# Kernel tuning notes

Hardware: AMD Instinct MI355X
Metric: run time of the kernel (lower is better)

The kernel has to match this reference:

```python
"""Hybrid decoder block: adaLN-conditioned macaron SwiGLU FFNs around a parallel, gate-merged pair of token mixers (chunkwise multi-scale retention and differential attention with ALiBi), followed by a final RMSNorm.

Inputs:  x (BATCH, SEQ, D_MODEL) float32, c (BATCH, D_MODEL) float32 conditioning vector, plus per-layer parameters stacked on a leading DEPTH axis.
Output:  (BATCH, SEQ, D_MODEL).
"""
import math
import jax, jax.numpy as jnp
from jax import lax

D_MODEL = 1024
BATCH = 8
SEQ = 2048
DEPTH = 1

RET_HEADS = 4
RET_QK_DIM = D_MODEL // RET_HEADS
RET_V_DIM = 2 * RET_QK_DIM
RET_CHUNK = 128
DIFF_HEAD_DIM = 64
DIFF_HEADS = D_MODEL // (2 * DIFF_HEAD_DIM)
DIFF_V_DIM = 2 * DIFF_HEAD_DIM
Q_BLOCK = 128
D_FF = 2816
N_BRANCH = 2
N_SUB = 3
N_MOD = 3
EPS = 1e-6

RET_QK_W = RET_HEADS * RET_QK_DIM
RET_V_W = RET_HEADS * RET_V_DIM
DIFF_QK_W = DIFF_HEADS * 2 * DIFF_HEAD_DIM
DIFF_V_W = DIFF_HEADS * DIFF_V_DIM
GATE_W = N_BRANCH * D_MODEL
IN_W = 2 * RET_QK_W + 2 * RET_V_W + 2 * DIFF_QK_W + DIFF_V_W + GATE_W
SPLIT_POINTS = (
    RET_QK_W,
    2 * RET_QK_W,
    2 * RET_QK_W + RET_V_W,
    2 * RET_QK_W + 2 * RET_V_W,
    2 * RET_QK_W + 2 * RET_V_W + DIFF_QK_W,
    2 * RET_QK_W + 2 * RET_V_W + 2 * DIFF_QK_W,
    2 * RET_QK_W + 2 * RET_V_W + 2 * DIFF_QK_W + DIFF_V_W,
)


def lambda_init(layer_idx):
    return 0.8 - 0.6 * math.exp(-0.3 * layer_idx)


def rmsnorm(x, g):
    xf = x.astype(jnp.float32)
    y = xf * lax.rsqrt(jnp.mean(xf * xf, axis=-1, keepdims=True) + EPS)
    return (y * g.astype(jnp.float32)).astype(x.dtype)


def modulate(x, g, shift, scale):
    return rmsnorm(x, g) * (1 + scale[:, None, :]) + shift[:, None, :]


def swiglu(h, w_in, w_out):
    a, b = jnp.split(h @ w_in, 2, axis=-1)
    return (jax.nn.silu(a) * b) @ w_out


def retention_chunkwise(q, k, v):
    """Causal multi-scale retention, chunkwise-recurrent form.
    q, k: (B, S, H, dk); v: (B, S, H, dv), float32. Returns (B, S, H, dv)."""
    B, S, H, dk = q.shape
    dv = v.shape[-1]
    C = RET_CHUNK
    N = S // C
    log_g = jnp.log1p(-jnp.exp2(-5.0 - jnp.arange(H, dtype=jnp.float32)))
    pos = jnp.arange(C, dtype=jnp.float32)
    rel = pos[:, None] - pos[None, :]
    decay_intra = jnp.where(rel[None] >= 0,
                            jnp.exp(jnp.maximum(rel, 0.0)[None] * log_g[:, None, None]),
                            0.0)
    xi = jnp.exp((pos + 1.0)[None, :] * log_g[:, None])[..., None]
    zeta = jnp.exp((C - 1.0 - pos)[None, :] * log_g[:, None])[..., None]
    g_chunk = jnp.exp(C * log_g)[:, None, None]

    def to_chunks(t):
        return t.reshape(B, N, C, H, t.shape[-1]).transpose(1, 0, 3, 2, 4)

    def step(R, inp):
        qc, kc, vc = inp
        intra = jnp.einsum('bhcd,bhsd->bhcs', qc, kc) * decay_intra
        o = (jnp.einsum('bhcs,bhse->bhce', intra, vc)
             + jnp.einsum('bhcd,bhde->bhce', qc, R) * xi)
        R = R * g_chunk + jnp.einsum('bhsd,bhse->bhde', kc * zeta, vc)
        return R, o

    R0 = jnp.zeros((B, H, dk, dv), jnp.float32)
    _, o = lax.scan(step, R0, (to_chunks(q), to_chunks(k), to_chunks(v)))
    return o.transpose(1, 0, 3, 2, 4).reshape(B, S, H, dv)


def diff_attention(q, k, v, lam):
    """Causal differential attention with ALiBi, swept over 128-query blocks.
    q, k: (B, H, 2, S, dh) float32; v: (B, H, S, dv) float32. Returns (B, S, H, dv)."""
    B, H, _, S, dh = q.shape
    dv = v.shape[-1]
    nb = S // Q_BLOCK
    scale = dh ** -0.5
    slopes = jnp.exp2(-8.0 * (jnp.arange(H, dtype=jnp.float32) + 1.0) / H)
    kpos = jnp.arange(S)

    def block(i):
        start = i * Q_BLOCK
        qb = lax.dynamic_slice_in_dim(q, start, Q_BLOCK, axis=3)
        qpos = start + jnp.arange(Q_BLOCK)
        dist = (qpos[:, None] - kpos[None, :]).astype(jnp.float32)
        bias = -slopes[:, None, None] * dist
        s = jnp.einsum('bhmqd,bhmkd->bhmqk', qb, k) * scale + bias[None, :, None]
        s = jnp.where(dist >= 0, s, -jnp.inf)
        p = jax.nn.softmax(s, axis=-1)
        a = p[:, :, 0] - lam * p[:, :, 1]
        return jnp.einsum('bhqk,bhkd->bhqd', a, v)

    o = lax.map(block, jnp.arange(nb))
    return o.transpose(1, 0, 3, 2, 4).reshape(B, S, H, dv)


def setup_inputs(seed: int = 0) -> dict:
    key = jax.random.key(seed)
    ks = jax.random.split(key, 18)
    L, D, F = DEPTH, D_MODEL, D_FF
    nrm = lambda k, shape, fan_in: jax.random.normal(k, shape, jnp.float32) * fan_in ** -0.5
    return {
        "x": jax.random.normal(ks[0], (BATCH, SEQ, D), jnp.float32),
        "c": jax.random.normal(ks[1], (BATCH, D), jnp.float32),
        "w_cond": nrm(ks[2], (L, D, N_SUB * N_MOD * D), D),
        "b_cond": 0.01 * jax.random.normal(ks[3], (L, N_SUB * N_MOD * D), jnp.float32),
        "g_norm": 1.0 + 0.02 * jax.random.normal(ks[4], (L, N_SUB, D), jnp.float32),
        "w_ffn1_in": nrm(ks[5], (L, D, 2 * F), D),
        "w_ffn1_out": nrm(ks[6], (L, F, D), F),
        "w_in": nrm(ks[7], (L, D, IN_W), D),
        "w_ret_out": nrm(ks[8], (L, RET_V_W, D), RET_V_W),
        "diff_lambda": 0.1 * jax.random.normal(ks[9], (L, 4, DIFF_HEAD_DIM), jnp.float32),
        "diff_subln": 1.0 + 0.02 * jax.random.normal(ks[10], (L, DIFF_V_DIM), jnp.float32),
        "w_diff_out": nrm(ks[11], (L, DIFF_V_W, D), DIFF_V_W),
        "w_out": nrm(ks[12], (L, D, D), D),
        "w_ffn2_in": nrm(ks[13], (L, D, 2 * F), D),
        "w_ffn2_out": nrm(ks[14], (L, F, D), F),
        "g_final": 1.0 + 0.02 * jax.random.normal(ks[15], (D,), jnp.float32),
    }


def reference(x, c, w_cond, b_cond, g_norm, w_ffn1_in, w_ffn1_out, w_in, w_ret_out,
              diff_lambda, diff_subln, w_diff_out, w_out, w_ffn2_in, w_ffn2_out, g_final):
    B, S, D = x.shape
    c_act = jax.nn.silu(c)
    for l in range(DEPTH):
        mod = (c_act @ w_cond[l] + b_cond[l]).reshape(B, N_SUB, N_MOD, D)

        h = modulate(x, g_norm[l, 0], mod[:, 0, 0], mod[:, 0, 1])
        x = x + 0.5 * mod[:, 0, 2][:, None, :] * swiglu(h, w_ffn1_in[l], w_ffn1_out[l])

        h = modulate(x, g_norm[l, 1], mod[:, 1, 0], mod[:, 1, 1])
        rq, rk, rv, rg, dq, dk_, dv_, gates = jnp.split(h @ w_in[l], SPLIT_POINTS, axis=-1)

        f32 = jnp.float32
        rq = rq.reshape(B, S, RET_HEADS, RET_QK_DIM).astype(f32)
        rk = rk.reshape(B, S, RET_HEADS, RET_QK_DIM).astype(f32) * RET_QK_DIM ** -0.5
        rv = rv.reshape(B, S, RET_HEADS, RET_V_DIM).astype(f32)
        ro = retention_chunkwise(rq, rk, rv)
        mu = jnp.mean(ro, axis=-1, keepdims=True)
        var = jnp.mean(jnp.square(ro - mu), axis=-1, keepdims=True)
        ro = ((ro - mu) * lax.rsqrt(var + EPS)).reshape(B, S, RET_V_W).astype(x.dtype)
        y_ret = (jax.nn.silu(rg) * ro) @ w_ret_out[l]

        lam_init = lambda_init(l)
        lp = diff_lambda[l].astype(f32)
        lam = jnp.exp(jnp.sum(lp[0] * lp[1])) - jnp.exp(jnp.sum(lp[2] * lp[3])) + lam_init
        dq = dq.reshape(B, S, DIFF_HEADS, 2, DIFF_HEAD_DIM).transpose(0, 2, 3, 1, 4).astype(f32)
        dk_ = dk_.reshape(B, S, DIFF_HEADS, 2, DIFF_HEAD_DIM).transpose(0, 2, 3, 1, 4).astype(f32)
        dv_ = dv_.reshape(B, S, DIFF_HEADS, DIFF_V_DIM).transpose(0, 2, 1, 3).astype(f32)
        do = diff_attention(dq, dk_, dv_, lam)
        do = rmsnorm(do, diff_subln[l]) * (1.0 - lam_init)
        y_diff = do.reshape(B, S, DIFF_V_W).astype(x.dtype) @ w_diff_out[l]

        gates = jax.nn.sigmoid(gates.reshape(B, S, N_BRANCH, D))
        y = gates[:, :, 0] * y_ret + gates[:, :, 1] * y_diff
        x = x + mod[:, 1, 2][:, None, :] * (y @ w_out[l])

        h = modulate(x, g_norm[l, 2], mod[:, 2, 0], mod[:, 2, 1])
        x = x + 0.5 * mod[:, 2, 2][:, None, :] * swiglu(h, w_ffn2_in[l], w_ffn2_out[l])

    return rmsnorm(x, g_final)
```

## Files before the change

kernel.hip:

```cpp
#include <hip/hip_runtime.h>
#include <hip/hip_cooperative_groups.h>
#include <cstdio>
#include <cstdint>
namespace cg = cooperative_groups;

#define LAS __attribute__((address_space(3)))
#define DI __device__ __forceinline__
typedef unsigned short bf16_t;
typedef short bf16x8 __attribute__((ext_vector_type(8)));
typedef float f32x4 __attribute__((ext_vector_type(4)));
typedef float f32x16 __attribute__((ext_vector_type(16)));
typedef unsigned u32x4 __attribute__((ext_vector_type(4)));
typedef unsigned u32x2 __attribute__((ext_vector_type(2)));
typedef short s16x4 __attribute__((ext_vector_type(4)));

constexpr int D = 1024, SEQ = 2048, NB = 8, M = NB * SEQ, FF = 2816, INW = 11264, NMOD = 9216;
constexpr int GB = 4, MG = GB * SEQ;
constexpr int C_RQ = 0, C_RK = 1024, C_RV = 2048, C_RG = 4096, C_DQ = 6144, C_DK = 7168, C_DV = 8192, C_GT = 9216;
constexpr float EPS = 1e-6f;
constexpr size_t MiB = 1u << 20;
constexpr size_t WS_CTL = 0, WS_BAR = 16384, CTL_ZERO = 65536, WS_MOD = 65536, WS_W1I = 1 * MiB, WS_W1O = 12 * MiB, WS_WIN = 18 * MiB, WS_WRO = 40 * MiB, WS_WDO = 44 * MiB, WS_WO = 46 * MiB,
                 WS_H = 48 * MiB, WS_BIG = 80 * MiB, WS_END = 256 * MiB;
constexpr int LDS_BYTES = 131072 + 256;

DI unsigned cvt_pk_bf16(float lo, float hi) { unsigned r; asm volatile("v_cvt_pk_bf16_f32 %0, %1, %2" : "=v"(r) : "v"(lo), "v"(hi)); return r; }
DI float bf_lo(unsigned w) { return __uint_as_float(w << 16); }
DI float bf_hi(unsigned w) { return __uint_as_float(w & 0xffff0000u); }
DI float sigmoidf_(float x) { return __builtin_amdgcn_rcpf(1.f + __expf(-x)); }
DI float siluf_(float x) { return x * sigmoidf_(x); }
DI int olane() { int l = __builtin_amdgcn_mbcnt_hi(~0u, __builtin_amdgcn_mbcnt_lo(~0u, 0u)); asm volatile("" : "+v"(l)); return l; }
DI float wave_sum(float v) {
    int l = __builtin_amdgcn_mbcnt_hi(~0u, __builtin_amdgcn_mbcnt_lo(~0u, 0u)); asm volatile("" : "+v"(l));
#pragma unroll
    for (int o = 1; o < 64; o <<= 1) v += __uint_as_float(__builtin_amdgcn_ds_bpermute((l ^ o) << 2, __float_as_uint(v)));
    return v;
}
DI float xhalf_sum(float v) { auto rr = __builtin_amdgcn_permlane32_swap(__float_as_uint(v), __float_as_uint(v), false, false); return __uint_as_float(rr[0]) + __uint_as_float(rr[1]); }
DI float xhalf_max(float v) { auto rr = __builtin_amdgcn_permlane32_swap(__float_as_uint(v), __float_as_uint(v), false, false); return fmaxf(__uint_as_float(rr[0]), __uint_as_float(rr[1])); }

namespace pg8 {
constexpr int BM = 256, BK = 64, HALF = 128, HTB = HALF * BK * 2, STAGE_BYTES = 8 * HTB, NXCD = 8, WGM = 8;
__host__ __device__ __forceinline__ int lds_byte(int r, int c) { const int st = (r >> 4) * 2 + (c >> 5), rr = r & 15, cc = c & 31, ob = rr * 64 + cc * 2; return st * 1024 + (ob ^ (((ob >> 9) & 1) << 5)); }
__host__ __device__ __forceinline__ void stage_rc(int b, int& R, int& C) { const int st = b / 1024, sb = b % 1024, swz = sb ^ (((sb >> 9) & 1) << 5); R = (st >> 1) * 16 + swz / 64; C = (st & 1) * 32 + (swz % 64) / 2; }
__host__ __device__ __forceinline__ int perm32(int rho) { const int n = rho >> 4, i = rho & 15; return 8 * (i >> 2) + 4 * n + (i & 3); }

struct Unit { int pm, pn; };
struct Gemm { const bf16_t* A; const bf16_t* Bt; int M, N, K, lda, ldb; };

struct StaticOrder {
    int nM, nN, nwg, G, c;
    __host__ __device__ void init(int M_, int N_, int G_, int c_) { nM = M_ / BM; nN = N_ / BM; nwg = nM * nN; G = G_; c = c_; }
    __host__ __device__ bool next(int i, Unit& u) const {
        const long L = (long)i * G + c; if (L >= nwg) return false;
        int wgid = (int)L; { const int q = nwg / NXCD, r = nwg % NXCD, xcd = wgid % NXCD, off = wgid / NXCD; wgid = (xcd < r ? xcd * (q + 1) : r * (q + 1) + (xcd - r) * q) + off; }
        const int nig = WGM * nN, gid = wgid / nig, fm = gid * WGM, gsz = (nM - fm) < WGM ? (nM - fm) : WGM;
        u.pm = fm + ((wgid % nig) % gsz); u.pn = (wgid % nig) / gsz; return true;
    }
};


struct EpiSwiglu {
    static constexpr bool PERM = true;
    bf16_t* U; int ldc;
    DI void operator()(const f32x4 (&acc)[2][2][4][2], const Unit& u, int wr, int wc, int fr, int fq) const {
        const int row0 = u.pm * BM + wr * 64 + fr, col0 = u.pn * 128 + wc * 32 + 8 * fq;
#pragma unroll
        for (int ai = 0; ai < 2; ++ai)
#pragma unroll
            for (int m = 0; m < 4; ++m) {
                bf16_t* rowp = U + (size_t)(row0 + ai * HALF + m * 16) * ldc + col0;
                const f32x4 a0 = acc[ai][0][m][0], a1 = acc[ai][0][m][1], b0 = acc[ai][1][m][0], b1 = acc[ai][1][m][1];
                float v[8];
#pragma unroll
                for (int i = 0; i < 4; ++i) { v[i] = siluf_(a0[i]) * b0[i]; v[4 + i] = siluf_(a1[i]) * b1[i]; }
                u32x4 w; w.x = cvt_pk_bf16(v[0], v[1]); w.y = cvt_pk_bf16(v[2], v[3]); w.z = cvt_pk_bf16(v[4], v[5]); w.w = cvt_pk_bf16(v[6], v[7]);
                *(u32x4*)rowp = w;
            }
    }
};
struct EpiResid {
    static constexpr bool PERM = false;
    const float* base; float* out; const float* gate; float coef; int b0;
    DI void operator()(const f32x4 (&acc)[2][2][4][2], const Unit& u, int wr, int wc, int fr, int fq) const {
        const int row0 = u.pm * BM + wr * 64 + fr, col0 = u.pn * BM + wc * 32 + 4 * fq;
        const float* gp = gate + (size_t)(b0 + (u.pm >> 3)) * NMOD + col0;
        f32x4 gv[2][2];
#pragma unroll
        for (int bj = 0; bj < 2; ++bj)
#pragma unroll
            for (int n = 0; n < 2; ++n) gv[bj][n] = *(const f32x4*)(gp + bj * HALF + n * 16) * coef;
#pragma unroll
        for (int ai = 0; ai < 2; ++ai)
#pragma unroll
            for (int m = 0; m < 4; ++m) {
                const size_t off = (size_t)(row0 + ai * HALF + m * 16) * D + col0;
#pragma unroll
                for (int bj = 0; bj < 2; ++bj)
#pragma unroll
                    for (int n = 0; n < 2; ++n) { const f32x4 x = *(const f32x4*)(base + off + bj * HALF + n * 16); *(f32x4*)(out + off + bj * HALF + n * 16) = x + gv[bj][n] * acc[ai][bj][m][n]; }
            }
    }
};
struct EpiProj {
    static constexpr bool PERM = true;
    bf16_t* P;
    DI void operator()(const f32x4 (&acc)[2][2][4][2], const Unit& u, int wr, int wc, int fr, int fq) const {
        const int row0 = u.pm * BM + wr * 64 + fr, col0 = u.pn * BM + wc * 32 + 8 * fq;
        const int t = u.pn >> 2; const int act = (t == 1) ? 1 : ((t == 4 || t == 5) ? 2 : ((t >= 9) ? 3 : 0));
#pragma unroll
        for (int ai = 0; ai < 2; ++ai)
#pragma unroll
            for (int m = 0; m < 4; ++m) {
                bf16_t* rowp = P + (size_t)(row0 + ai * HALF + m * 16) * INW + col0;
#pragma unroll
                for (int bj = 0; bj < 2; ++bj) {
                    f32x4 v0 = acc[ai][bj][m][0], v1 = acc[ai][bj][m][1];
                    if (act == 1) { v0 = v0 * 0.0625f; v1 = v1 * 0.0625f; }
                    else if (act == 2) {
#pragma unroll
                        for (int i = 0; i < 4; ++i) { v0[i] = siluf_(v0[i]); v1[i] = siluf_(v1[i]); } }
                    else if (act == 3) {
#pragma unroll
                        for (int i = 0; i < 4; ++i) { v0[i] = sigmoidf_(v0[i]); v1[i] = sigmoidf_(v1[i]); } }
                    u32x4 w; w.x = cvt_pk_bf16(v0[0], v0[1]); w.y = cvt_pk_bf16(v0[2], v0[3]); w.z = cvt_pk_bf16(v1[0], v1[1]); w.w = cvt_pk_bf16(v1[2], v1[3]);
                    *(u32x4*)(rowp + bj * HALF) = w;
                }
            }
    }
};
struct EpiY {
    static constexpr bool PERM = true;
    bf16_t* P; int gcol; int add;
    DI void operator()(const f32x4 (&acc)[2][2][4][2], const Unit& u, int wr, int wc, int fr, int fq) const {
        const int row0 = u.pm * BM + wr * 64 + fr, col0 = u.pn * BM + wc * 32 + 8 * fq;
#pragma unroll
        for (int ai = 0; ai < 2; ++ai)
#pragma unroll
            for (int m = 0; m < 4; ++m) {
                bf16_t* rowp = P + (size_t)(row0 + ai * HALF + m * 16) * INW + col0;
#pragma unroll
                for (int bj = 0; bj < 2; ++bj) {
                    const f32x4 v0 = acc[ai][bj][m][0], v1 = acc[ai][bj][m][1];
                    const u32x4 g = *(const u32x4*)(rowp + gcol + bj * HALF);
                    float o[8];
                    o[0] = bf_lo(g.x) * v0[0]; o[1] = bf_hi(g.x) * v0[1]; o[2] = bf_lo(g.y) * v0[2]; o[3] = bf_hi(g.y) * v0[3];
                    o[4] = bf_lo(g.z) * v1[0]; o[5] = bf_hi(g.z) * v1[1]; o[6] = bf_lo(g.w) * v1[2]; o[7] = bf_hi(g.w) * v1[3];
                    if (add) { const u32x4 y = *(const u32x4*)(rowp + bj * HALF);
                        o[0] += bf_lo(y.x); o[1] += bf_hi(y.x); o[2] += bf_lo(y.y); o[3] += bf_hi(y.y); o[4] += bf_lo(y.z); o[5] += bf_hi(y.z); o[6] += bf_lo(y.w); o[7] += bf_hi(y.w); }
                    u32x4 w; w.x = cvt_pk_bf16(o[0], o[1]); w.y = cvt_pk_bf16(o[2], o[3]); w.z = cvt_pk_bf16(o[4], o[5]); w.w = cvt_pk_bf16(o[6], o[7]);
                    *(u32x4*)(rowp + bj * HALF) = w;
                }
            }
    }
};

template <class Epi, class Sched>
DI void gemm_phase(LAS unsigned char* lds, const Gemm g, const Sched& S, const Epi& E, const int wid) {
    const int lane = olane(), tid = wid * 64 + lane, wr = wid >> 2, wc = wid & 3, fr = lane & 15, fq = lane >> 4;
    const int K = g.K, nt = K / BK;
    unsigned voffA[2], voffB[2];
#pragma unroll
    for (int i = 0; i < 2; ++i) { int R, C; stage_rc(tid * 16 + i * 8192, R, C); const int Rb = Epi::PERM ? ((R & ~31) + perm32(R & 31)) : R;
        voffA[i] = (unsigned)(R * g.lda + C) * 2u; voffB[i] = (unsigned)(Rb * g.ldb + C) * 2u; }
    const size_t kstep = (size_t)(BK * 2);
    const size_t hsA = (size_t)HALF * g.lda * 2, hsB = (size_t)HALF * g.ldb * 2;
    const size_t tsA = 2 * hsA, tsB = 2 * hsB;
    const unsigned ldsw = (unsigned)wid * 1024u;
    const int aoff = lds_byte(wr * 64 + fr, fq * 8), boff = lds_byte(wc * 32 + fr, fq * 8);
#define PG8_SA(b, h) (((b) * 2 + (h)) * HTB)
#define PG8_SB(b, h) ((4 + (b) * 2 + (h)) * HTB)
// ... 48 lines not shown
#pragma unroll
        for (int a = 0; a < 2; ++a)
#pragma unroll
            for (int b = 0; b < 2; ++b)
#pragma unroll
                for (int m = 0; m < 4; ++m)
#pragma unroll
                    for (int n = 0; n < 2; ++n) acc[a][b][m][n] = (f32x4){0.f, 0.f, 0.f, 0.f};
        cur = nxt; cA = nA; cB = nB; ++ui;
        if (wr == 1) PG8_BAR;
    }
    PG8_WAIT_V(0);
    PG8_BAR;
#undef PG8_SA
#undef PG8_SB
#undef PG8_STAGE
#undef PG8_LDA
#undef PG8_LDB
#undef PG8_MMA
#undef PG8_WAIT_V
#undef PG8_WAIT_L
#undef PG8_BAR
#undef PG8_SCHED
}
}

namespace att {
typedef short v4i16_t __attribute__((ext_vector_type(4)));
DI int fsw(int row) { return ((row & 3) << 2) | ((row >> 2) & 3); }
DI s16x4 vtr(LAS const unsigned char* p) { return __builtin_bit_cast(s16x4, __builtin_amdgcn_ds_read_tr16_b64_v4i16((LAS v4i16_t*)p)); }
DI void dma16(const void* g, LAS unsigned char* l) { __builtin_amdgcn_global_load_lds((const unsigned*)g, (LAS unsigned*)l, 16, 0, 0); }
#define MFMA32(a, b, c) __builtin_amdgcn_mfma_f32_32x32x16_bf16((a), (b), (c), 0, 0, 0)
DI bf16x8 pack8(const f32x16& x, int s8) {
    u32x4 p; p.x = cvt_pk_bf16(x[s8 + 0], x[s8 + 1]); p.y = cvt_pk_bf16(x[s8 + 2], x[s8 + 3]); p.z = cvt_pk_bf16(x[s8 + 4], x[s8 + 5]); p.w = cvt_pk_bf16(x[s8 + 6], x[s8 + 7]);
    return __builtin_bit_cast(bf16x8, p);
}
#define WAITV0() asm volatile("s_waitcnt vmcnt(0)" ::: "memory")

DI void diff_unit(LAS unsigned char* lds, bf16_t* P, int b, int head, int qb, float lam, const float* subln, const int wid) {
    const int lane = olane(), r = lane & 31, h = lane >> 5;
    const int mp = wid >> 2, qg = wid & 3, q0 = 128 * qb + 32 * qg, iq = q0 + r;
    bf16_t* rowb = P + (size_t)b * SEQ * INW;
    bf16x8 qf[4];
    { const bf16_t* qp = rowb + (size_t)iq * INW + C_DQ + head * 128 + mp * 64 + 8 * h;
#pragma unroll
      for (int ks = 0; ks < 4; ++ks) qf[ks] = *(const bf16x8*)(qp + 16 * ks); }
    const int NT = 2 * (qb + 1);
    unsigned koff[2], voff[2];
#pragma unroll
    for (int i = 0; i < 2; ++i) { const int L = wid * 2 + i, row = 4 * L + (lane >> 4), p = lane & 15, ch = p ^ fsw(row);
        koff[i] = (unsigned)(row * INW + C_DK + head * 128 + ch * 8) * 2u; voff[i] = (unsigned)(row * INW + C_DV + head * 128 + ch * 8) * 2u; }
    const char* gb = (const char*)rowb;
    const float slope = __builtin_amdgcn_exp2f(-(float)(head + 1));
    const float c1 = 0.125f * 1.4426950408889634f, c2 = slope * 1.4426950408889634f;
    const int fr_ = fsw(r);
    int kadr[4];
#pragma unroll
    for (int ks = 0; ks < 4; ++ks) kadr[ks] = 256 * r + 16 * ((8 * mp + 2 * ks + h) ^ fr_);
    const int i16 = lane & 15, q4 = i16 >> 2, p4 = i16 & 3, gg = (lane >> 4) & 1;
    int vlow[2], ebx[4];
#pragma unroll
    for (int jh = 0; jh < 2; ++jh) vlow[jh] = 256 * (8 * jh + 4 * h + q4) + 16 * ((2 * gg + (p4 >> 1)) ^ (2 * jh + h)) + 8 * (p4 & 1);
#pragma unroll
    for (int eb = 0; eb < 4; ++eb) ebx[eb] = 64 * (eb ^ q4);
    f32x16 o[4];
#pragma unroll
    for (int eb = 0; eb < 4; ++eb) o[eb] = (f32x16){};
    float mrun = -1e30f, lrun = 0.f;
#define DIFF_DMA(t, bi) do { const char* src_ = gb + (size_t)(t) * 64 * INW * 2; _Pragma("unroll") for (int i_ = 0; i_ < 2; ++i_) { \
        dma16(src_ + koff[i_], lds + (bi) * 32768 + (wid * 2 + i_) * 1024); dma16(src_ + voff[i_], lds + (bi) * 32768 + 16384 + (wid * 2 + i_) * 1024); } } while (0)
    DIFF_DMA(0, 0);
    for (int t = 0; t < NT; ++t) {
        WAITV0(); __syncthreads();
        if (t + 1 < NT) DIFF_DMA(t + 1, (t + 1) & 1);
        if (64 * t <= q0 + 31) {
            LAS const unsigned char* Kb = lds + (t & 1) * 32768; LAS const unsigned char* Vb = Kb + 16384;
            f32x16 st[2];
#pragma unroll
            for (int kb = 0; kb < 2; ++kb) { st[kb] = (f32x16){};
#pragma unroll
                for (int ks = 0; ks < 4; ++ks) { const bf16x8 kf = *(const LAS bf16x8*)(Kb + kb * 8192 + kadr[ks]); st[kb] = MFMA32(kf, qf[ks], st[kb]); } }
            const float base = (float)(64 * t + 4 * h - iq) * c2;
            const int lim = iq - 64 * t - 4 * h;
            const bool msk = (64 * t + 63 > q0);
            float mx = -1e30f;
#pragma unroll
            for (int kb = 0; kb < 2; ++kb)
#pragma unroll
                for (int i = 0; i < 16; ++i) { const int jrel = 32 * kb + (i & 3) + 8 * (i >> 2);
                    float s = st[kb][i] * c1 + (base + c2 * (float)jrel);
                    if (msk && jrel > lim) s = -INFINITY;
                    st[kb][i] = s; mx = fmaxf(mx, s); }
            mx = xhalf_max(mx);
            const float mnew = fmaxf(mrun, mx), alpha = __builtin_amdgcn_exp2f(mrun - mnew);
            mrun = mnew;
            float ls = 0.f;
#pragma unroll
            for (int kb = 0; kb < 2; ++kb)
#pragma unroll
                for (int i = 0; i < 16; ++i) { const float p = __builtin_amdgcn_exp2f(st[kb][i] - mnew); st[kb][i] = p; ls += p; }
            lrun = lrun * alpha + ls;
#pragma unroll
            for (int eb = 0; eb < 4; ++eb) o[eb] = o[eb] * alpha;
            bf16x8 pf[4];
#pragma unroll
            for (int s = 0; s < 4; ++s) pf[s] = pack8(st[s >> 1], 8 * (s & 1));
#pragma unroll
            for (int s = 0; s < 4; ++s)
#pragma unroll
                for (int eb = 0; eb < 4; ++eb) {
                    const s16x4 lo = vtr(Vb + vlow[0] + ebx[eb] + 4096 * s), hi = vtr(Vb + vlow[1] + ebx[eb] + 4096 * s);
                    const bf16x8 vf = __builtin_shufflevector(lo, hi, 0, 1, 2, 3, 4, 5, 6, 7);
                    o[eb] = MFMA32(vf, pf[s], o[eb]);
                }
        }
    }
#undef DIFF_DMA
    { const float lt = xhalf_sum(lrun), inv = 1.f / lt;
#pragma unroll
      for (int eb = 0; eb < 4; ++eb) o[eb] = o[eb] * inv; }
    __syncthreads();
    LAS float* X = (LAS float*)(lds + qg * 16384);
    if (mp == 1) {
#pragma unroll
        for (int eb = 0; eb < 4; ++eb)
#pragma unroll
            for (int i = 0; i < 16; ++i) X[(eb * 16 + i) * 64 + lane] = o[eb][i];
    }
    __syncthreads();
    if (mp == 0) {
        float ss = 0.f;
#pragma unroll
        for (int eb = 0; eb < 4; ++eb)
#pragma unroll
            for (int i = 0; i < 16; ++i) { const float d = o[eb][i] - lam * X[(eb * 16 + i) * 64 + lane]; o[eb][i] = d; ss += d * d; }
        ss = xhalf_sum(ss);
        const float rs = __builtin_amdgcn_rsqf(ss * (1.f / 128.f) + EPS) * 0.8f;
        bf16_t* op = rowb + (size_t)iq * INW + C_DQ + head * 128 + 4 * h;
#pragma unroll
        for (int eb = 0; eb < 4; ++eb)
#pragma unroll
            for (int g4 = 0; g4 < 4; ++g4) { const int e = 32 * eb + 8 * g4; const f32x4 w = *(const f32x4*)(subln + e + 4 * h);
                u32x2 v; v.x = cvt_pk_bf16(o[eb][4 * g4 + 0] * rs * w[0], o[eb][4 * g4 + 1] * rs * w[1]); v.y = cvt_pk_bf16(o[eb][4 * g4 + 2] * rs * w[2], o[eb][4 * g4 + 3] * rs * w[3]);
                *(u32x2*)(op + e) = v; }
    }
    __syncthreads();
}

DI void ret_unit(LAS unsigned char* lds, bf16_t* P, int b, int head, int qb, const int wid) {
    const int lane = olane(), r = lane & 31, h = lane >> 5;
    const int hh = wid >> 2, qg = wid & 3, q0 = 128 * qb + 32 * qg, iq = q0 + r;
    bf16_t* rowb = P + (size_t)b * SEQ * INW;
    bf16x8 qf[8];
    { const bf16_t* qp = rowb + (size_t)iq * INW + C_RQ + head * 256 + 128 * hh + 8 * h;
#pragma unroll
      for (int ks = 0; ks < 8; ++ks) qf[ks] = *(const bf16x8*)(qp + 16 * ks); }
    const int NT = 4 * (qb + 1);
    unsigned goff[6];
#pragma unroll
    for (int i = 0; i < 6; ++i) { const int L = wid * 6 + i;
        if (L < 16) { const int row = 2 * L + (lane >> 5), pos = lane & 31, ch = (pos & 16) + ((pos & 15) ^ fsw(row)); goff[i] = (unsigned)(row * INW + C_RK + head * 256 + ch * 8) * 2u; }
        else { const int row = L - 16, ch = (lane & 48) + ((lane & 15) ^ fsw(row)); goff[i] = (unsigned)(row * INW + C_RV + head * 512 + ch * 8) * 2u; } }
    const char* gb = (const char*)rowb;
    const float lg = __builtin_amdgcn_logf(1.f - __builtin_amdgcn_exp2f(-5.f - (float)head));
    const int fr_ = fsw(r);
    const int i16 = lane & 15, q4 = i16 >> 2, p4 = i16 & 3, gg = (lane >> 4) & 1;
    int vlow[2], ebx[4];
#pragma unroll
    for (int jh = 0; jh < 2; ++jh) vlow[jh] = 1024 * (8 * jh + 4 * h + q4) + 16 * ((2 * gg + (p4 >> 1)) ^ (2 * jh + h)) + 8 * (p4 & 1) + 512 * hh;
#pragma unroll
    for (int e3 = 0; e3 < 4; ++e3) ebx[e3] = 64 * (e3 ^ q4);
    LAS float* XS = (LAS float*)(lds + 98304 + wid * 4096) + lane;
    LAS const float* XP = (LAS const float*)(lds + 98304 + (wid ^ 4) * 4096) + lane;
    f32x16 o[8];
#pragma unroll
    for (int eb = 0; eb < 8; ++eb) o[eb] = (f32x16){};
#define RET_DMA(t, bi) do { const char* src_ = gb + (size_t)(t) * 32 * INW * 2; _Pragma("unroll") for (int i_ = 0; i_ < 6; ++i_) dma16(src_ + goff[i_], lds + (bi) * 49152 + (wid * 6 + i_) * 1024); } while (0)
    RET_DMA(0, 0);
    for (int t = 0; t < NT; ++t) {
        WAITV0(); __syncthreads();
        if (t + 1 < NT) RET_DMA(t + 1, (t + 1) & 1);
        const bool live = (32 * t <= q0 + 31);
        LAS const unsigned char* Kb = lds + (t & 1) * 49152; LAS const unsigned char* Vb = Kb + 16384;
        f32x16 st = (f32x16){};
        if (live) {
#pragma unroll
            for (int ks = 0; ks < 8; ++ks) { const bf16x8 kf = *(const LAS bf16x8*)(Kb + 512 * r + 256 * hh + 16 * ((2 * ks + h) ^ fr_)); st = MFMA32(kf, qf[ks], st); }
#pragma unroll
            for (int i = 0; i < 16; ++i) XS[i * 64] = st[i];
        }
        __syncthreads();
        if (live) {
#pragma unroll
            for (int i = 0; i < 16; ++i) st[i] += XP[i * 64];
            const float dist0 = (float)(iq - 32 * t - 4 * h);
            const bool msk = (32 * t + 31 > q0);
#pragma unroll
            for (int i = 0; i < 16; ++i) { const float d = dist0 - (float)((i & 3) + 8 * (i >> 2));
                float p = st[i] * __builtin_amdgcn_exp2f(lg * d);
                if (msk && d < 0.f) p = 0.f;
                st[i] = p; }
            bf16x8 pf[2];
            pf[0] = pack8(st, 0); pf[1] = pack8(st, 8);
#pragma unroll
            for (int s = 0; s < 2; ++s)
#pragma unroll
                for (int eb = 0; eb < 8; ++eb) {
                    const int co = 256 * (eb >> 2) + 16384 * s;
                    const s16x4 lo = vtr(Vb + vlow[0] + ebx[eb & 3] + co), hi = vtr(Vb + vlow[1] + ebx[eb & 3] + co);
                    const bf16x8 vf = __builtin_shufflevector(lo, hi, 0, 1, 2, 3, 4, 5, 6, 7);
                    o[eb] = MFMA32(vf, pf[s], o[eb]);
                }
        }
    }
#undef RET_DMA
    float s1 = 0.f, s2 = 0.f;
#pragma unroll
    for (int eb = 0; eb < 8; ++eb)
#pragma unroll
        for (int i = 0; i < 16; ++i) { const float v = o[eb][i]; s1 += v; s2 += v * v; }
    s1 = xhalf_sum(s1); s2 = xhalf_sum(s2);
    __syncthreads();
    LAS float* ST = (LAS float*)lds;
    if (h == 0) { ST[(wid * 32 + r) * 2] = s1; ST[(wid * 32 + r) * 2 + 1] = s2; }
    __syncthreads();
    { const float t1 = s1 + ST[((wid ^ 4) * 32 + r) * 2], t2 = s2 + ST[((wid ^ 4) * 32 + r) * 2 + 1];
      const float mean = t1 * (1.f / 512.f); const float var = fmaxf(t2 * (1.f / 512.f) - mean * mean, 0.f);
      const float rstd = __builtin_amdgcn_rsqf(var + EPS);
      bf16_t* op = rowb + (size_t)iq * INW + C_RG + head * 512 + 256 * hh + 4 * h;
#pragma unroll
      for (int eb = 0; eb < 8; ++eb)
#pragma unroll
          for (int g4 = 0; g4 < 4; ++g4) { bf16_t* pp = op + 32 * eb + 8 * g4; const u32x2 gq = *(const u32x2*)pp;
              u32x2 v; v.x = cvt_pk_bf16((o[eb][4 * g4 + 0] - mean) * rstd * bf_lo(gq.x), (o[eb][4 * g4 + 1] - mean) * rstd * bf_hi(gq.x));
              v.y = cvt_pk_bf16((o[eb][4 * g4 + 2] - mean) * rstd * bf_lo(gq.y), (o[eb][4 * g4 + 3] - mean) * rstd * bf_hi(gq.y));
              *(u32x2*)pp = v; } }
    __syncthreads();
}
}

DI void tr_item(const float* W, int K, int N, bf16_t* WT, int mode, LAS float* scr, int item, int lane) {
    const int nblk = N / 32, kb = item / nblk, nb = item % nblk, k0 = 64 * kb, n0 = 32 * nb;
    int rowbase = n0;
    if (mode) { const int which = n0 / FF, j = n0 - which * FF; rowbase = 256 * (j / 128) + 128 * which + (j % 128); }
#pragma unroll 8
    for (int i = 0; i < 32; ++i) { const int kk = 2 * i + (lane >> 5); scr[kk * 33 + (lane & 31)] = W[(size_t)(k0 + kk) * N + n0 + (lane & 31)]; }
    asm volatile("s_waitcnt lgkmcnt(0)" ::: "memory");
    const int c = lane & 7;
#pragma unroll
    for (int j = 0; j < 4; ++j) { const int n = (lane >> 3) + 8 * j; const LAS float* s = scr + (8 * c) * 33 + n;
        u32x4 o; o.x = cvt_pk_bf16(s[0 * 33], s[1 * 33]); o.y = cvt_pk_bf16(s[2 * 33], s[3 * 33]); o.z = cvt_pk_bf16(s[4 * 33], s[5 * 33]); o.w = cvt_pk_bf16(s[6 * 33], s[7 * 33]);
        *(u32x4*)(WT + (size_t)(rowbase + n) * K + k0 + 8 * c) = o; }
    asm volatile("s_waitcnt lgkmcnt(0)" ::: "memory");
}
DI void modulate_rows(const float* X, const float* g, const float* modsub, bf16_t* H, int ngw, const int wid) {
    const int lane = olane(), gw = blockIdx.x * 8 + wid;
    for (int m = gw; m < M; m += ngw) {
        const float* shift = modsub + (size_t)(m >> 11) * NMOD; const float* scale = shift + D;
        const f32x4* xr = (const f32x4*)(X + (size_t)m * D) + lane;
        f32x4 v[4]; float ss = 0.f;
#pragma unroll
        for (int j = 0; j < 4; ++j) { v[j] = xr[64 * j]; ss += (v[j].x * v[j].x + v[j].y * v[j].y) + (v[j].z * v[j].z + v[j].w * v[j].w); }
        const float rstd = __builtin_amdgcn_rsqf(wave_sum(ss) * (1.f / D) + EPS);
#pragma unroll
        for (int j = 0; j < 4; ++j) { const int k = 4 * (lane + 64 * j);
            const f32x4 gv = *(const f32x4*)(g + k), sc = *(const f32x4*)(scale + k), sh = *(const f32x4*)(shift + k);
            const f32x4 y = (v[j] * rstd * gv) * (sc + 1.f) + sh;
            u32x2 w; w.x = cvt_pk_bf16(y.x, y.y); w.y = cvt_pk_bf16(y.z, y.w);
            *(u32x2*)(H + (size_t)m * D + k) = w; }
    }
}

#define XB_TMO      128
#define XB_XCNT(j)  (256  + 64 * (j))
#define XB_XSUB(j)  (1280 + 64 * (j))
#define XB_XGEN(j)  (2304 + 64 * (j))
#define XB_TOP      3328
#define XB_TOPGEN   3392
#define XCD_BAR_WORDS 3456
#define XB_SPIN_CAP (1u << 18)
DI unsigned xb_ld(unsigned* p)              { return __hip_atomic_load(p, __ATOMIC_RELAXED, __HIP_MEMORY_SCOPE_AGENT); }
DI unsigned xb_add(unsigned* p, unsigned v) { return __hip_atomic_fetch_add(p, v, __ATOMIC_RELAXED, __HIP_MEMORY_SCOPE_AGENT); }
DI unsigned xb_xcc_id() { return (unsigned)__builtin_amdgcn_s_getreg((3 << 11) | 20) & 0xFu; }
#define XB_SPIN(cond, bar) do { unsigned _sp = 0; while (cond) { __builtin_amdgcn_s_sleep(1); \
    if ((++_sp & 255u) == 0u) { if (xb_ld(&(bar)[XB_TMO])) break; if (_sp > XB_SPIN_CAP) { atomicAdd(&(bar)[XB_TMO], 1u); break; } } } } while (0)
struct XcdBarrier { unsigned* bar; unsigned x; volatile LAS unsigned* st; };
DI XcdBarrier xcd_barrier_post(unsigned* bar, volatile LAS unsigned* st, bool lead) {
    XcdBarrier b; b.bar = bar; b.x = xb_xcc_id(); b.st = st;
    if (lead) (void)xb_add(&bar[XB_XCNT(b.x)], 1u);
    return b;
}
DI void xcd_barrier_complete(unsigned* bar, unsigned x, unsigned& nloc, unsigned& nx) {
    const unsigned G = gridDim.x * gridDim.y * gridDim.z;
    unsigned sum, cnt, mine, sp = 0u;
    for (;;) {
        sum = 0u; cnt = 0u; mine = 0u;
#pragma unroll
        for (unsigned j = 0; j < 16; ++j) { const unsigned c = xb_ld(&bar[XB_XCNT(j)]); sum += c; cnt += (c > 0u) ? 1u : 0u; mine = (j == x) ? c : mine; }
        if (sum == G) break;
        __builtin_amdgcn_s_sleep(1);
        if ((++sp & 255u) == 0u) { if (xb_ld(&bar[XB_TMO])) break; if (sp > XB_SPIN_CAP) { atomicAdd(&bar[XB_TMO], 1u); break; } }
    }
    nloc = mine > 0u ? mine : 1u; nx = cnt > 0u ? cnt : 1u;
}
DI void xcd_barrier(const XcdBarrier& b, bool lead) {
    asm volatile("s_waitcnt vmcnt(0)" ::: "memory");
    __syncthreads();
    if (lead) {
        unsigned* bar = b.bar;
        __builtin_amdgcn_s_waitcnt(0);
        unsigned nloc = b.st[0], nx = b.st[1];
        if (nloc == 0u) { xcd_barrier_complete(bar, b.x, nloc, nx); b.st[0] = nloc; b.st[1] = nx; }
        const unsigned old = xb_add(&bar[XB_XSUB(b.x)], 1u);
        const unsigned gen = old / nloc;
        if (old + 1u == (gen + 1u) * nloc) {
            __builtin_amdgcn_fence(__ATOMIC_RELEASE, "agent");
            asm volatile("s_waitcnt vmcnt(0)" ::: "memory");
            const unsigned og = xb_add(&bar[XB_TOP], 1u);
            const unsigned tg = og / nx;
            if (og + 1u == (tg + 1u) * nx) xb_add(&bar[XB_TOPGEN], 1u);
            else XB_SPIN(xb_ld(&bar[XB_TOPGEN]) == tg, bar);
            __builtin_amdgcn_fence(__ATOMIC_ACQUIRE, "agent");
            xb_add(&bar[XB_XGEN(b.x)], 1u);
            asm volatile("s_waitcnt vmcnt(0)" ::: "memory");
        } else {
            XB_SPIN(xb_ld(&bar[XB_XGEN(b.x)]) == gen, bar);
            __builtin_amdgcn_fence(__ATOMIC_ACQUIRE, "agent");
            asm volatile("s_waitcnt vmcnt(0)" ::: "memory");
        }
    }
    __syncthreads();
}

struct Args { const float* in[16]; float* out; unsigned char* ws; };

__global__ void __launch_bounds__(512, 2) mega(Args a) {
    extern __shared__ __attribute__((aligned(16))) unsigned char lds_raw[];
    LAS unsigned char* lds = (LAS unsigned char*)lds_raw;
    cg::grid_group grid = cg::this_grid();
    const int wid = __builtin_amdgcn_readfirstlane((int)threadIdx.x >> 6);
    const int G = gridDim.x, ngw = G * 8;
    unsigned char* ws = a.ws;
    const float* x_in = a.in[0];
    float* out = a.out;
    float* mod = (float*)(ws + WS_MOD);
    unsigned* ctl = (unsigned*)(ws + WS_CTL);
    bf16_t* W1I = (bf16_t*)(ws + WS_W1I); bf16_t* W1O = (bf16_t*)(ws + WS_W1O); bf16_t* WIN = (bf16_t*)(ws + WS_WIN);
    bf16_t* WRO = (bf16_t*)(ws + WS_WRO); bf16_t* WDO = (bf16_t*)(ws + WS_WDO); bf16_t* WO = (bf16_t*)(ws + WS_WO);
    bf16_t* H = (bf16_t*)(ws + WS_H); bf16_t* BIG = (bf16_t*)(ws + WS_BIG);
    LAS unsigned* sflag = (LAS unsigned*)(lds + 131072);
    if (wid == 0) { const int l0 = olane(); if (l0 < 8) sflag[l0] = 0u; }
    __syncthreads();
    const XcdBarrier xbar = xcd_barrier_post((unsigned*)(ws + WS_BAR), (volatile LAS unsigned*)(sflag + 2), wid == 0 && olane() == 0);
#define GSYNC() xcd_barrier(xbar, wid == 0 && olane() == 0)

    for (int item = blockIdx.x; item < NMOD / 64; item += G) {
        const int lane = olane(), tid = wid * 64 + lane;
        LAS float* cs = (LAS float*)lds; LAS float* red = (LAS float*)(lds + 32768);
        for (int i = tid; i < NB * D; i += 512) cs[i] = siluf_(a.in[1][i]);
        __syncthreads();
        const int col = item * 64 + lane, k0 = wid * 128;
        float acc[8];
#pragma unroll
        for (int b = 0; b < 8; ++b) acc[b] = 0.f;
        const float* wp = a.in[2] + (size_t)k0 * NMOD + col;
#pragma unroll 8
        for (int k = 0; k < 128; ++k) { const float w = wp[(size_t)k * NMOD];
#pragma unroll
            for (int b = 0; b < 8; ++b) acc[b] += cs[b * D + k0 + k] * w; }
#pragma unroll
        for (int b = 0; b < 8; ++b) red[(wid * 8 + b) * 64 + lane] = acc[b];
        __syncthreads();
        { float s = 0.f;
#pragma unroll
          for (int w = 0; w < 8; ++w) s += red[(w * 8 + wid) * 64 + lane];
          mod[(size_t)wid * NMOD + col] = s + a.in[3][col]; }
        __syncthreads();
    }
    {
        const int lane = olane(), gw = blockIdx.x * 8 + wid;
        LAS float* scr = (LAS float*)(lds + wid * 16384);
        constexpr int I_FI = (D / 64) * (2 * FF / 32), I_FO = (FF / 64) * (D / 32), I_IN = (D / 64) * (INW / 32), I_RO = (2048 / 64) * (D / 32), I_DO = (D / 64) * (D / 32);
        constexpr int NIT = I_FI + I_FO + I_IN + I_RO + 2 * I_DO;
        for (int it = gw; it < NIT; it += ngw) {
            int r = it;
            if (r < I_FI) { tr_item(a.in[5], D, 2 * FF, W1I, 1, scr, r, lane); continue; } r -= I_FI;
            if (r < I_FO) { tr_item(a.in[6], FF, D, W1O, 0, scr, r, lane); continue; } r -= I_FO;
            if (r < I_IN) { tr_item(a.in[7], D, INW, WIN, 0, scr, r, lane); continue; } r -= I_IN;
            if (r < I_RO) { tr_item(a.in[8], 2048, D, WRO, 0, scr, r, lane); continue; } r -= I_RO;
            if (r < I_DO) { tr_item(a.in[11], D, D, WDO, 0, scr, r, lane); continue; } r -= I_DO;
            tr_item(a.in[12], D, D, WO, 0, scr, r, lane);
        }
    }
    grid.sync();

#pragma unroll 1
    for (int stage = 0; stage < 2; ++stage) {
        modulate_rows(stage == 0 ? x_in : out, a.in[4] + (stage == 0 ? 0 : 2 * D), mod + (stage == 0 ? 0 : 2 * 3 * D), H, ngw, wid);
        GSYNC();
        { pg8::Gemm g{H, W1I, M, 2 * FF, D, D, D}; pg8::StaticOrder S; S.init(M, 2 * FF, G, (int)blockIdx.x);
          pg8::EpiSwiglu E{BIG, FF};
          pg8::gemm_phase<pg8::EpiSwiglu, pg8::StaticOrder>(lds, g, S, E, wid); }
        GSYNC();
        { pg8::Gemm g{BIG, W1O, M, D, FF, FF, FF}; pg8::StaticOrder S; S.init(M, D, G, (int)blockIdx.x);
          pg8::EpiResid E{stage == 0 ? x_in : out, out, mod + (stage == 0 ? 0 : 2 * 3 * D) + 2 * D, 0.5f, 0};
          pg8::gemm_phase<pg8::EpiResid, pg8::StaticOrder>(lds, g, S, E, wid); }
        GSYNC();
        if (stage == 1) break;

        modulate_rows(out, a.in[4] + D, mod + 3 * D, H, ngw, wid);
        {
            const int lane = olane(), gw = blockIdx.x * 8 + wid;
            LAS float* scr = (LAS float*)(lds + wid * 16384);
            constexpr int I_FI = (D / 64) * (2 * FF / 32), I_FO = (FF / 64) * (D / 32);
            for (int it = gw; it < I_FI + I_FO; it += ngw) {
                if (it < I_FI) tr_item(a.in[13], D, 2 * FF, W1I, 1, scr, it, lane);
                else tr_item(a.in[14], FF, D, W1O, 0, scr, it - I_FI, lane);
            }
        }
        GSYNC();
        { const int lane = olane(); const float* lp = a.in[9]; const float s01 = wave_sum(lp[lane] * lp[64 + lane]), s23 = wave_sum(lp[128 + lane] * lp[192 + lane]);
          if (wid == 0 && lane == 0) ((LAS float*)sflag)[1] = __expf(s01) - __expf(s23) + 0.2f; }
#pragma unroll 1
        for (int grp = 0; grp < NB / GB; ++grp) {
            { pg8::Gemm g{H + (size_t)grp * MG * D, WIN, MG, INW, D, D, D}; pg8::StaticOrder S; S.init(MG, INW, G, (int)blockIdx.x);
              pg8::EpiProj E{BIG};
              pg8::gemm_phase<pg8::EpiProj, pg8::StaticOrder>(lds, g, S, E, wid); }
            GSYNC();
            for (;;) {
                if (wid == 0 && olane() == 0) sflag[0] = atomicAdd(ctl + 64 * grp, 1u);
                __syncthreads();
                const int u = (int)sflag[0];
                __syncthreads();
                if (u >= 256 + 512) break;
                if (u < 256) { const int qb = 15 - (u >> 4), bh = u & 15; att::ret_unit(lds, BIG, bh >> 2, bh & 3, qb, wid); }
                else { const int j = u - 256, qb = 15 - (j >> 5), bh = j & 31; att::diff_unit(lds, BIG, bh >> 3, bh & 7, qb, ((LAS float*)sflag)[1], a.in[10], wid); }
            }
            GSYNC();
            { pg8::StaticOrder S; S.init(MG, D, G, (int)blockIdx.x);
              { pg8::Gemm g{BIG + C_RG, WRO, MG, D, 2048, INW, 2048}; pg8::EpiY E{BIG, C_GT, 0}; pg8::gemm_phase<pg8::EpiY, pg8::StaticOrder>(lds, g, S, E, wid); }
              { pg8::Gemm g{BIG + C_DQ, WDO, MG, D, D, INW, D}; pg8::EpiY E{BIG, C_GT + D, 1}; pg8::gemm_phase<pg8::EpiY, pg8::StaticOrder>(lds, g, S, E, wid); } }
            GSYNC();
            { pg8::Gemm g{BIG, WO, MG, D, D, INW, D}; pg8::StaticOrder S; S.init(MG, D, G, (int)blockIdx.x);
              float* o2 = out + (size_t)grp * MG * D;
              pg8::EpiResid E{o2, o2, mod + 3 * D + 2 * D, 1.0f, grp * GB};
              pg8::gemm_phase<pg8::EpiResid, pg8::StaticOrder>(lds, g, S, E, wid); }
            GSYNC();
        }
    }
    const int lane = olane(), gw = blockIdx.x * 8 + wid;
    for (int m = gw; m < M; m += ngw) {
        f32x4* xr = (f32x4*)(out + (size_t)m * D) + lane;
        f32x4 v[4]; float ss = 0.f;
#pragma unroll
        for (int j = 0; j < 4; ++j) { v[j] = xr[64 * j]; ss += (v[j].x * v[j].x + v[j].y * v[j].y) + (v[j].z * v[j].z + v[j].w * v[j].w); }
        const float rstd = __builtin_amdgcn_rsqf(wave_sum(ss) * (1.f / D) + EPS);
#pragma unroll
        for (int j = 0; j < 4; ++j) { const f32x4 gv = *(const f32x4*)(a.in[15] + 4 * (lane + 64 * j)); xr[64 * j] = v[j] * rstd * gv; }
    }
}

extern "C" void kernel_launch(void* const* d_in, const int* in_sizes, int n_in, void* d_out, int out_size, void* d_ws, size_t ws_size, hipStream_t stream) {
    static int grid = 0;
    if (grid == 0) {
        if (n_in != 16 || out_size != M * D || ws_size < WS_END) { fprintf(stderr, "kernel_launch: unexpected problem (n_in %d out %d ws %zu)\n", n_in, out_size, ws_size); grid = -1; return; }
        int dev = 0, cus = 0, per_cu = 0;
        hipGetDevice(&dev); hipDeviceGetAttribute(&cus, hipDeviceAttributeMultiprocessorCount, dev);
        hipFuncSetAttribute((const void*)mega, hipFuncAttributeMaxDynamicSharedMemorySize, LDS_BYTES);
        hipOccupancyMaxActiveBlocksPerMultiprocessor(&per_cu, (const void*)mega, 512, LDS_BYTES);
        if (per_cu < 1) { fprintf(stderr, "kernel_launch: occupancy query says %d blocks per CU\n", per_cu); per_cu = 1; }
        grid = cus * 1;
    }
    if (grid < 0) return;
    hipMemsetAsync((char*)d_ws + WS_CTL, 0, CTL_ZERO, stream);
    Args a{};
    for (int i = 0; i < 16; ++i) a.in[i] = (const float*)d_in[i];
    a.out = (float*)d_out; a.ws = (unsigned char*)d_ws;
    void* args[] = {&a};
    hipError_t e = hipLaunchCooperativeKernel((const void*)mega, dim3(grid), dim3(512), args, LDS_BYTES, stream);
    if (e != hipSuccess) fprintf(stderr, "cooperative launch failed: %s (grid %d)\n", hipGetErrorString(e), grid);
}
```

Before: 1.778 ms.

## Fold score scale and decay into projection epilogue, lazy-rescale diff softmax

The projection epilogue now pre-scales the diff-attention Q columns by the softmax scale times log2e. It also folds a per-row retention decay factor into the retention Q scaling. This lets the attention inner loops drop per-element multiplies and exponentials. Diff attention now walks key tiles in reverse, seeds the scores with the ALiBi bias before the MFMA, and rescales the running max only when it grows by more than a threshold, skipping most per-tile o/l rescaling. Retention uses one row factor instead of a per-element exp2. Workspace pointers are also wrapped in scalar-register barriers to control register pressure, which adds some risk to numerical range and to code-generation behaviour.

Result: faster. 1.732 ms (-2.5%).

```diff
diff --git a/kernel.hip b/kernel.hip
--- a/kernel.hip
+++ b/kernel.hip
@@ -28,6 +28,8 @@
 DI float bf_hi(unsigned w) { return __uint_as_float(w & 0xffff0000u); }
 DI float sigmoidf_(float x) { return __builtin_amdgcn_rcpf(1.f + __expf(-x)); }
 DI float siluf_(float x) { return x * sigmoidf_(x); }
+DI unsigned char* opq(unsigned char* p) { asm volatile("" : "+s"(p)); return p; }
+DI int opqi(int v) { asm volatile("" : "+s"(v)); return v; }
 DI int olane() { int l = __builtin_amdgcn_mbcnt_hi(~0u, __builtin_amdgcn_mbcnt_lo(~0u, 0u)); asm volatile("" : "+v"(l)); return l; }
 DI float wave_sum(float v) {
     int l = __builtin_amdgcn_mbcnt_hi(~0u, __builtin_amdgcn_mbcnt_lo(~0u, 0u)); asm volatile("" : "+v"(l));
@@ -106,7 +108,8 @@
     bf16_t* P;
     DI void operator()(const f32x4 (&acc)[2][2][4][2], const Unit& u, int wr, int wc, int fr, int fq) const {
         const int row0 = u.pm * BM + wr * 64 + fr, col0 = u.pn * BM + wc * 32 + 8 * fq;
-        const int t = u.pn >> 2; const int act = (t == 1) ? 1 : ((t == 4 || t == 5) ? 2 : ((t >= 9) ? 3 : 0));
+        const int t = u.pn >> 2; const int act = (t == 1) ? 1 : ((t == 4 || t == 5) ? 2 : ((t >= 9) ? 3 : ((t == 6) ? 4 : 0)));
+        const float lgh = __builtin_amdgcn_logf(1.f - __builtin_amdgcn_exp2f(-5.f - (float)(u.pn & 3)));
 #pragma unroll
         for (int ai = 0; ai < 2; ++ai)
 #pragma unroll
@@ -115,7 +118,8 @@
 #pragma unroll
                 for (int bj = 0; bj < 2; ++bj) {
                     f32x4 v0 = acc[ai][bj][m][0], v1 = acc[ai][bj][m][1];
-                    if (act == 1) { v0 = v0 * 0.0625f; v1 = v1 * 0.0625f; }
+                    if (act == 1) { const float f = 0.0625f * __builtin_amdgcn_exp2f(lgh * (float)(31 - ((row0 + m * 16) & 31))); v0 = v0 * f; v1 = v1 * f; }
+                    else if (act == 4) { v0 = v0 * 0.18033688011112042f; v1 = v1 * 0.18033688011112042f; }
                     else if (act == 2) {
 #pragma unroll
                         for (int i = 0; i < 4; ++i) { v0[i] = siluf_(v0[i]); v1[i] = siluf_(v1[i]); } }
@@ -270,7 +274,7 @@
         koff[i] = (unsigned)(row * INW + C_DK + head * 128 + ch * 8) * 2u; voff[i] = (unsigned)(row * INW + C_DV + head * 128 + ch * 8) * 2u; }
     const char* gb = (const char*)rowb;
     const float slope = __builtin_amdgcn_exp2f(-(float)(head + 1));
-    const float c1 = 0.125f * 1.4426950408889634f, c2 = slope * 1.4426950408889634f;
+    const float c2 = slope * 1.4426950408889634f, c2x5 = 5.f * c2;
     const int fr_ = fsw(r);
     int kadr[4];
 #pragma unroll
@@ -281,56 +285,83 @@
     for (int jh = 0; jh < 2; ++jh) vlow[jh] = 256 * (8 * jh + 4 * h + q4) + 16 * ((2 * gg + (p4 >> 1)) ^ (2 * jh + h)) + 8 * (p4 & 1);
 #pragma unroll
     for (int eb = 0; eb < 4; ++eb) ebx[eb] = 64 * (eb ^ q4);
+    int vadr[2][4];
+#pragma unroll
+    for (int jh = 0; jh < 2; ++jh)
+#pragma unroll
+        for (int eb = 0; eb < 4; ++eb) vadr[jh][eb] = vlow[jh] + ebx[eb];
     f32x16 o[4];
 #pragma unroll
     for (int eb = 0; eb < 4; ++eb) o[eb] = (f32x16){};
-    float mrun = -1e30f, lrun = 0.f;
+    float mrun = 0.f, lrun = 0.f; bool first = true;
 #define DIFF_DMA(t, bi) do { const char* src_ = gb + (size_t)(t) * 64 * INW * 2; _Pragma("unroll") for (int i_ = 0; i_ < 2; ++i_) { \
         dma16(src_ + koff[i_], lds + (bi) * 32768 + (wid * 2 + i_) * 1024); dma16(src_ + voff[i_], lds + (bi) * 32768 + 16384 + (wid * 2 + i_) * 1024); } } while (0)
-    DIFF_DMA(0, 0);
-    for (int t = 0; t < NT; ++t) {
+    DIFF_DMA(NT - 1, 0);
+    for (int it = 0; it < NT; ++it) {
+        const int t = NT - 1 - it;
         WAITV0(); __syncthreads();
-        if (t + 1 < NT) DIFF_DMA(t + 1, (t + 1) & 1);
+        if (it + 1 < NT) DIFF_DMA(t - 1, (it + 1) & 1);
         if (64 * t <= q0 + 31) {
-            LAS const unsigned char* Kb = lds + (t & 1) * 32768; LAS const unsigned char* Vb = Kb + 16384;
+            LAS const unsigned char* Kb = lds + (it & 1) * 32768; LAS const unsigned char* Vb = Kb + 16384;
+            const float base = (float)(64 * t + 4 * h - iq) * c2 - mrun;
             f32x16 st[2];
-#pragma unroll
-            for (int kb = 0; kb < 2; ++kb) { st[kb] = (f32x16){};
+            { float bv = base;
+#pragma unroll
+              for (int kb = 0; kb < 2; ++kb)
+#pragma unroll
+                  for (int i = 0; i < 16; ++i) { st[kb][i] = bv; bv += ((i & 3) == 3) ? c2x5 : c2; } }
+#pragma unroll
+            for (int kb = 0; kb < 2; ++kb) {
 #pragma unroll
                 for (int ks = 0; ks < 4; ++ks) { const bf16x8 kf = *(const LAS bf16x8*)(Kb + kb * 8192 + kadr[ks]); st[kb] = MFMA32(kf, qf[ks], st[kb]); } }
-            const float base = (float)(64 * t + 4 * h - iq) * c2;
-            const int lim = iq - 64 * t - 4 * h;
-            const bool msk = (64 * t + 63 > q0);
-            float mx = -1e30f;
+            __builtin_amdgcn_sched_barrier(0);
+            if (64 * t + 63 > q0) {
+                const int lim = iq - 64 * t - 4 * h;
+#pragma unroll
+                for (int kb = 0; kb < 2; ++kb)
+#pragma unroll
+                    for (int i = 0; i < 16; ++i) if (32 * kb + (i & 3) + 8 * (i >> 2) > lim) st[kb][i] = -INFINITY;
+            }
+            float mx = fmaxf(st[0][0], st[1][0]);
+#pragma unroll
+            for (int i = 1; i < 16; ++i) mx = fmaxf(mx, fmaxf(st[0][i], st[1][i]));
+            mx = xhalf_max(mx);
+            if (first) {
+                first = false; mrun = mx;
+#pragma unroll
+                for (int kb = 0; kb < 2; ++kb)
+#pragma unroll
+                    for (int i = 0; i < 16; ++i) st[kb][i] -= mx;
+            } else if (__any(mx > 5.f)) {
+                const float dl = fmaxf(mx, 0.f), alpha = __builtin_amdgcn_exp2f(-dl);
+                mrun += dl; lrun *= alpha;
+#pragma unroll
+                for (int kb = 0; kb < 2; ++kb)
+#pragma unroll
+                    for (int i = 0; i < 16; ++i) st[kb][i] -= dl;
+#pragma unroll
+                for (int eb = 0; eb < 4; ++eb) o[eb] = o[eb] * alpha;
+            }
+            float ls = 0.f;
 #pragma unroll
             for (int kb = 0; kb < 2; ++kb)
 #pragma unroll
-                for (int i = 0; i < 16; ++i) { const int jrel = 32 * kb + (i & 3) + 8 * (i >> 2);
-                    float s = st[kb][i] * c1 + (base + c2 * (float)jrel);
-                    if (msk && jrel > lim) s = -INFINITY;
-                    st[kb][i] = s; mx = fmaxf(mx, s); }
-            mx = xhalf_max(mx);
-            const float mnew = fmaxf(mrun, mx), alpha = __builtin_amdgcn_exp2f(mrun - mnew);
-            mrun = mnew;
-            float ls = 0.f;
-#pragma unroll
-            for (int kb = 0; kb < 2; ++kb)
-#pragma unroll
-                for (int i = 0; i < 16; ++i) { const float p = __builtin_amdgcn_exp2f(st[kb][i] - mnew); st[kb][i] = p; ls += p; }
-            lrun = lrun * alpha + ls;
-#pragma unroll
-            for (int eb = 0; eb < 4; ++eb) o[eb] = o[eb] * alpha;
+                for (int i = 0; i < 16; ++i) { const float p = __builtin_amdgcn_exp2f(st[kb][i]); st[kb][i] = p; ls += p; }
+            lrun += ls;
             bf16x8 pf[4];
 #pragma unroll
             for (int s = 0; s < 4; ++s) pf[s] = pack8(st[s >> 1], 8 * (s & 1));
-#pragma unroll
-            for (int s = 0; s < 4; ++s)
+            __builtin_amdgcn_sched_barrier(0);
+#pragma unroll
+            for (int s = 0; s < 4; ++s) {
 #pragma unroll
                 for (int eb = 0; eb < 4; ++eb) {
-                    const s16x4 lo = vtr(Vb + vlow[0] + ebx[eb] + 4096 * s), hi = vtr(Vb + vlow[1] + ebx[eb] + 4096 * s);
+                    const s16x4 lo = vtr(Vb + vadr[0][eb] + 4096 * s), hi = vtr(Vb + vadr[1][eb] + 4096 * s);
                     const bf16x8 vf = __builtin_shufflevector(lo, hi, 0, 1, 2, 3, 4, 5, 6, 7);
                     o[eb] = MFMA32(vf, pf[s], o[eb]);
                 }
+                __builtin_amdgcn_sched_barrier(0);
+            }
         }
     }
 #undef DIFF_DMA
@@ -411,13 +442,14 @@
         if (live) {
 #pragma unroll
             for (int i = 0; i < 16; ++i) st[i] += XP[i * 64];
-            const float dist0 = (float)(iq - 32 * t - 4 * h);
-            const bool msk = (32 * t + 31 > q0);
-#pragma unroll
-            for (int i = 0; i < 16; ++i) { const float d = dist0 - (float)((i & 3) + 8 * (i >> 2));
-                float p = st[i] * __builtin_amdgcn_exp2f(lg * d);
-                if (msk && d < 0.f) p = 0.f;
-                st[i] = p; }
+            const float rowf = __builtin_amdgcn_exp2f(lg * (float)(iq - 32 * t - 31));
+#pragma unroll
+            for (int i = 0; i < 16; ++i) st[i] *= rowf;
+            if (32 * t + 31 > q0) {
+                const int lim = iq - 32 * t - 4 * h;
+#pragma unroll
+                for (int i = 0; i < 16; ++i) if ((i & 3) + 8 * (i >> 2) > lim) st[i] = 0.f;
+            }
             bf16x8 pf[2];
             pf[0] = pack8(st, 0); pf[1] = pack8(st, 8);
 #pragma unroll
@@ -472,7 +504,7 @@
     asm volatile("s_waitcnt lgkmcnt(0)" ::: "memory");
 }
 DI void modulate_rows(const float* X, const float* g, const float* modsub, bf16_t* H, int ngw, const int wid) {
-    const int lane = olane(), gw = blockIdx.x * 8 + wid;
+    const int lane = olane(), gw = opqi(blockIdx.x * 8 + wid);
     for (int m = gw; m < M; m += ngw) {
         const float* shift = modsub + (size_t)(m >> 11) * NMOD; const float* scale = shift + D;
         const f32x4* xr = (const f32x4*)(X + (size_t)m * D) + lane;
@@ -561,11 +593,16 @@
     unsigned char* ws = a.ws;
     const float* x_in = a.in[0];
     float* out = a.out;
-    float* mod = (float*)(ws + WS_MOD);
-    unsigned* ctl = (unsigned*)(ws + WS_CTL);
-    bf16_t* W1I = (bf16_t*)(ws + WS_W1I); bf16_t* W1O = (bf16_t*)(ws + WS_W1O); bf16_t* WIN = (bf16_t*)(ws + WS_WIN);
-    bf16_t* WRO = (bf16_t*)(ws + WS_WRO); bf16_t* WDO = (bf16_t*)(ws + WS_WDO); bf16_t* WO = (bf16_t*)(ws + WS_WO);
-    bf16_t* H = (bf16_t*)(ws + WS_H); bf16_t* BIG = (bf16_t*)(ws + WS_BIG);
+#define mod ((float*)(opq(ws) + WS_MOD))
+#define ctl ((unsigned*)(opq(ws) + WS_CTL))
+#define W1I ((bf16_t*)(opq(ws) + WS_W1I))
+#define W1O ((bf16_t*)(opq(ws) + WS_W1O))
+#define WIN ((bf16_t*)(opq(ws) + WS_WIN))
+#define WRO ((bf16_t*)(opq(ws) + WS_WRO))
+#define WDO ((bf16_t*)(opq(ws) + WS_WDO))
+#define WO ((bf16_t*)(opq(ws) + WS_WO))
+#define H ((bf16_t*)(opq(ws) + WS_H))
+#define BIG ((bf16_t*)(opq(ws) + WS_BIG))
     LAS unsigned* sflag = (LAS unsigned*)(lds + 131072);
     if (wid == 0) { const int l0 = olane(); if (l0 < 8) sflag[l0] = 0u; }
     __syncthreads();
@@ -596,7 +633,7 @@
         __syncthreads();
     }
     {
-        const int lane = olane(), gw = blockIdx.x * 8 + wid;
+        const int lane = olane(), gw = opqi(blockIdx.x * 8 + wid);
         LAS float* scr = (LAS float*)(lds + wid * 16384);
         constexpr int I_FI = (D / 64) * (2 * FF / 32), I_FO = (FF / 64) * (D / 32), I_IN = (D / 64) * (INW / 32), I_RO = (2048 / 64) * (D / 32), I_DO = (D / 64) * (D / 32);
         constexpr int NIT = I_FI + I_FO + I_IN + I_RO + 2 * I_DO;
@@ -628,7 +665,7 @@
 
         modulate_rows(out, a.in[4] + D, mod + 3 * D, H, ngw, wid);
         {
-            const int lane = olane(), gw = blockIdx.x * 8 + wid;
+            const int lane = olane(), gw = opqi(blockIdx.x * 8 + wid);
             LAS float* scr = (LAS float*)(lds + wid * 16384);
             constexpr int I_FI = (D / 64) * (2 * FF / 32), I_FO = (FF / 64) * (D / 32);
             for (int it = gw; it < I_FI + I_FO; it += ngw) {
@@ -666,7 +703,7 @@
             GSYNC();
         }
     }
-    const int lane = olane(), gw = blockIdx.x * 8 + wid;
+    const int lane = olane(), gw = opqi(blockIdx.x * 8 + wid);
     for (int m = gw; m < M; m += ngw) {
         f32x4* xr = (f32x4*)(out + (size_t)m * D) + lane;
         f32x4 v[4]; float ss = 0.f;
```
